# Optimization experiments

Measured on AMD Instinct MI355X. Metric: run time of the kernel, lower is better.

The kernel has to match this reference:

```python
"""One post-norm (DeepNorm) hybrid decoder layer with two parallel causal token mixers.

Each layer: one combined input projection of the residual stream x, whose columns are split into
  * mixer A: DSA-style sparse attention (lightweight ReLU token indexer -> top-k key selection -> gathered softmax attention)
  * mixer B: differential attention (two softmax maps per head, difference weighted by a learned lambda)
  * a Mamba-style SiLU gate path per branch, and one per-channel sigmoid merge gate per branch.
Branch outputs are gated by SiLU(z), lifted to D_MODEL by per-branch projections, merged with sigmoid gates,
sent through one output projection, then x <- LayerNorm(alpha*x + mix). A Gemma-3n style per-layer input
embedding p[i] is then projected, gated by sigmoid(W x) and added. Both mixers add a T5 learned relative
position bias (32 causal log buckets per head, one table shared by all layers).

Inputs: x (BATCH, SEQ, D_MODEL) f32, p (DEPTH, BATCH, SEQ, 256) f32, stacked per-layer weights, shared rel_bias (32, 12).
Output: (BATCH, SEQ, D_MODEL).
"""
import math
import jax, jax.numpy as jnp
from jax import lax

D_MODEL = 1024
BATCH = 1
SEQ = 16384
DEPTH = 1

A_HEADS = 8
A_HEAD_DIM = 64
A_WIDTH = A_HEADS * A_HEAD_DIM
IDX_HEADS = 8
IDX_DIM = 64
TOPK_MAX = 256
B_HEADS = 4
B_QK_DIM = 64
B_V_DIM = 2 * B_QK_DIM
B_WIDTH = B_HEADS * B_V_DIM
N_BUCKETS = 32
MAX_DISTANCE = 128
N_BIAS_HEADS = A_HEADS + B_HEADS
PLE_DIM = 256
Q_BLOCK = 128
LN_EPS = 1e-5
RMS_EPS = 1e-5
DEEPNORM_ALPHA = (2 * DEPTH) ** 0.25
DEEPNORM_BETA = (8 * DEPTH) ** -0.25

IN_SIZES = (
    A_WIDTH, A_WIDTH, A_WIDTH, A_WIDTH,
    IDX_HEADS * IDX_DIM, IDX_DIM, IDX_HEADS,
    B_HEADS * 2 * B_QK_DIM, B_HEADS * 2 * B_QK_DIM,
    B_WIDTH, B_WIDTH,
    D_MODEL, D_MODEL,
)
IN_COLS = sum(IN_SIZES)


def _split_points():
    pts, acc = [], 0
    for s in IN_SIZES[:-1]:
        acc += s
        pts.append(acc)
    return pts


def _layer_norm(x, g, b):
    xf = x.astype(jnp.float32)
    mu = jnp.mean(xf, axis=-1, keepdims=True)
    var = jnp.mean(jnp.square(xf - mu), axis=-1, keepdims=True)
    return ((xf - mu) * lax.rsqrt(var + LN_EPS) * g.astype(jnp.float32) + b.astype(jnp.float32)).astype(x.dtype)


def _rms_norm(x, g):
    xf = x.astype(jnp.float32)
    ms = jnp.mean(jnp.square(xf), axis=-1, keepdims=True)
    return (xf * lax.rsqrt(ms + RMS_EPS) * g.astype(jnp.float32)).astype(x.dtype)


def _rel_bucket(dist):
    """Causal T5 bucket of distance t - s >= 0: 16 exact buckets, 16 log-spaced up to MAX_DISTANCE."""
    n = jnp.maximum(dist, 0)
    max_exact = N_BUCKETS // 2
    nf = jnp.maximum(n, 1).astype(jnp.float32)
    large = max_exact + (jnp.log(nf / max_exact) / math.log(MAX_DISTANCE / max_exact)
                         * (N_BUCKETS - max_exact)).astype(jnp.int32)
    large = jnp.minimum(large, N_BUCKETS - 1)
    return jnp.where(n < max_exact, n, large)


def _blocks(a):
    """[B, S, ...] -> [S / Q_BLOCK, B, Q_BLOCK, ...]"""
    b, s = a.shape[:2]
    return jnp.moveaxis(a.reshape((b, s // Q_BLOCK, Q_BLOCK) + a.shape[2:]), 1, 0)


def _unblocks(a):
    """[S / Q_BLOCK, B, Q_BLOCK, ...] -> [B, S, ...]"""
    a = jnp.moveaxis(a, 0, 1)
    return a.reshape((a.shape[0], a.shape[1] * a.shape[2]) + a.shape[3:])


def _dsa_mixer(q, k, v, qi, ki, wi, bias_by_dist):
    """DSA sparse attention.
    q, k, v: [B, L, HA, DA]; qi: [B, L, HI, DI]; ki: [B, L, DI]; wi: [B, L, HI]; bias_by_dist: [L, HA].
    I[t,s] = sum_h w[t,h] * relu(q_idx[t,h] . k_idx[s]); each query keeps the top-k causal keys
    (shared by all heads) and attends over the gathered keys."""
    L = q.shape[1]
    topk = min(TOPK_MAX, L // 4)
    key_pos = jnp.arange(L)
    t0s = jnp.arange(L // Q_BLOCK) * Q_BLOCK

    def block(args):
        qb, qib, wib, t0 = args
        tq = t0 + jnp.arange(Q_BLOCK)
        dots = jnp.einsum('bqhd,bsd->bqhs', qib, ki).astype(jnp.float32) * (IDX_DIM ** -0.5)
        score = jnp.einsum('bqh,bqhs->bqs', wib.astype(jnp.float32) * (IDX_HEADS ** -0.5), jax.nn.relu(dots))
        causal = key_pos[None, :] <= tq[:, None]
        score = jnp.where(causal[None], score, -jnp.inf)
        _, idx = lax.top_k(score, topk)
        k_sel = jax.vmap(lambda kk, ii: kk[ii])(k, idx)
        v_sel = jax.vmap(lambda vv, ii: vv[ii])(v, idx)
        dist = tq[None, :, None] - idx
        valid = dist >= 0
        bias = bias_by_dist[jnp.maximum(dist, 0)]
        logits = (jnp.einsum('bqhd,bqkhd->bqhk', qb, k_sel).astype(jnp.float32) * (A_HEAD_DIM ** -0.5)
                  + jnp.swapaxes(bias, -1, -2).astype(jnp.float32))
        logits = jnp.where(valid[:, :, None, :], logits, -jnp.inf)
        probs = jax.nn.softmax(logits, axis=-1)
        return jnp.einsum('bqhk,bqkhd->bqhd', probs.astype(v.dtype), v_sel)

    out = lax.map(block, (_blocks(q), _blocks(qi), _blocks(wi), t0s))
    return _unblocks(out)


def _diff_mixer(q, k, v, lam, bias_by_dist):
    """Causal differential attention, swept over 128-query blocks.
    q, k: [B, L, HB, 2, DQ]; v: [B, L, HB, DV]; lam: scalar; bias_by_dist: [L, HB].
    out = (softmax(q1 k1^T + b) - lam * softmax(q2 k2^T + b)) v"""
    L = q.shape[1]
    key_pos = jnp.arange(L)
    t0s = jnp.arange(L // Q_BLOCK) * Q_BLOCK

    def block(args):
        qb, t0 = args
        tq = t0 + jnp.arange(Q_BLOCK)
        dist = tq[:, None] - key_pos[None, :]
        bias = jnp.moveaxis(bias_by_dist[jnp.maximum(dist, 0)], -1, 0)
        logits = (jnp.einsum('bqhmd,bshmd->bhmqs', qb, k).astype(jnp.float32) * (B_QK_DIM ** -0.5)
                  + bias[None, :, None].astype(jnp.float32))
        logits = jnp.where(dist >= 0, logits, -jnp.inf)
        probs = jax.nn.softmax(logits, axis=-1)
        attn = probs[:, :, 0] - lam * probs[:, :, 1]
        return jnp.einsum('bhqs,bshe->bqhe', attn.astype(v.dtype), v)

    out = lax.map(block, (_blocks(q), t0s))
    return _unblocks(out)


def setup_inputs(seed: int = 0) -> dict:
    key = jax.random.key(seed)
    ks = jax.random.split(key, 14)
    f32 = jnp.float32
    x = jax.random.normal(ks[0], (BATCH, SEQ, D_MODEL), f32)
    p = jax.random.normal(ks[1], (DEPTH, BATCH, SEQ, PLE_DIM), f32)
    w_in = jax.random.normal(ks[2], (DEPTH, D_MODEL, IN_COLS), f32) * D_MODEL ** -0.5
    w_pa = jax.random.normal(ks[3], (DEPTH, A_WIDTH, D_MODEL), f32) * A_WIDTH ** -0.5
    w_pb = jax.random.normal(ks[4], (DEPTH, B_WIDTH, D_MODEL), f32) * B_WIDTH ** -0.5
    w_o = jax.random.normal(ks[5], (DEPTH, D_MODEL, D_MODEL), f32) * (D_MODEL ** -0.5 * DEEPNORM_BETA)
    lambda_qk = jax.random.normal(ks[6], (DEPTH, 4, B_QK_DIM), f32) * 0.1
    subln_w = 1.0 + 0.01 * jax.random.normal(ks[7], (DEPTH, B_V_DIM), f32)
    ln_g = 1.0 + 0.01 * jax.random.normal(ks[8], (DEPTH, D_MODEL), f32)
    ln_b = 0.01 * jax.random.normal(ks[9], (DEPTH, D_MODEL), f32)
    w_ple = jax.random.normal(ks[10], (DEPTH, PLE_DIM, D_MODEL), f32) * (PLE_DIM ** -0.5 * 0.5)
    w_ple_gate = jax.random.normal(ks[11], (DEPTH, D_MODEL, D_MODEL), f32) * D_MODEL ** -0.5
    rel_bias = jax.random.normal(ks[12], (N_BUCKETS, N_BIAS_HEADS), f32) * 0.5
    return {"x": x, "p": p, "w_in": w_in, "w_pa": w_pa, "w_pb": w_pb, "w_o": w_o,
            "lambda_qk": lambda_qk, "subln_w": subln_w, "ln_g": ln_g, "ln_b": ln_b,
            "w_ple": w_ple, "w_ple_gate": w_ple_gate, "rel_bias": rel_bias}


def reference(x, p, w_in, w_pa, w_pb, w_o, lambda_qk, subln_w, ln_g, ln_b, w_ple, w_ple_gate, rel_bias):
    b, L, _ = x.shape
    split_pts = _split_points()
    bias_by_dist = rel_bias[_rel_bucket(jnp.arange(L))]
    bias_a = bias_by_dist[:, :A_HEADS]
    bias_b = bias_by_dist[:, A_HEADS:]
    for i in range(DEPTH):
        h = x @ w_in[i]
        (a_q, a_k, a_v, a_z, i_q, i_k, i_w,
         b_q, b_k, b_v, b_z, g_a, g_b) = jnp.split(h, split_pts, axis=-1)

        o_a = _dsa_mixer(a_q.reshape(b, L, A_HEADS, A_HEAD_DIM),
                         a_k.reshape(b, L, A_HEADS, A_HEAD_DIM),
                         a_v.reshape(b, L, A_HEADS, A_HEAD_DIM),
                         i_q.reshape(b, L, IDX_HEADS, IDX_DIM), i_k, i_w, bias_a)
        y_a = o_a.reshape(b, L, A_WIDTH) * jax.nn.silu(a_z)

        lam_init = 0.8 - 0.6 * math.exp(-0.3 * i)
        lq = lambda_qk[i].astype(jnp.float32)
        lam = jnp.exp(jnp.sum(lq[0] * lq[1])) - jnp.exp(jnp.sum(lq[2] * lq[3])) + lam_init
        o_b = _diff_mixer(b_q.reshape(b, L, B_HEADS, 2, B_QK_DIM),
                          b_k.reshape(b, L, B_HEADS, 2, B_QK_DIM),
                          b_v.reshape(b, L, B_HEADS, B_V_DIM), lam, bias_b)
        o_b = _rms_norm(o_b, subln_w[i]) * (1.0 - lam_init)
        y_b = o_b.reshape(b, L, B_WIDTH) * jax.nn.silu(b_z)

        merged = jax.nn.sigmoid(g_a) * (y_a @ w_pa[i]) + jax.nn.sigmoid(g_b) * (y_b @ w_pb[i])
        mix = merged @ w_o[i]

        x = _layer_norm(DEEPNORM_ALPHA * x + mix, ln_g[i], ln_b[i])
        x = x + jax.nn.sigmoid(x @ w_ple_gate[i]) * (p[i] @ w_ple[i])
    return x
```

## Files before the change

### kernel.hip

```cpp
#include <hip/hip_runtime.h>
#include <hip/hip_cooperative_groups.h>
#include <cstdint>
#include <cstdio>

typedef unsigned short bf16_t;
typedef unsigned u32x4 __attribute__((ext_vector_type(4)));
typedef unsigned u32x2 __attribute__((ext_vector_type(2)));

constexpr int L = 16384, DM = 1024, PLE = 256;
constexpr int IN_COLS = 6728;
constexpr int NTOK = 2816;
constexpr int C_AQ = 0, C_AK = 512, C_BQ = 1024, C_BK = 1536, C_IQ = 2048, C_IK = 2560, C_IW = 2624;
constexpr int WT_TOK = 0, WT_VT = 2816, WT_Z = 3840, WT_G = 4864, WT_ROWS = 6912;
constexpr float ALPHA = 1.18920711500272f;
constexpr float LAM_INIT = 0.2f;

constexpr size_t MiB = 1u << 20;
constexpr size_t WS_CTL = 0;
constexpr size_t WS_BT = 512 * 1024;
constexpr size_t WS_WIN = 1 * MiB;
constexpr size_t WS_WPA = 15 * MiB;
constexpr size_t WS_WPB = 16 * MiB;
constexpr size_t WS_WO = 17 * MiB;
constexpr size_t WS_WGT = 19 * MiB;
// ... 308 lines not shown
            for (int s2 = 0; s2 < 2; ++s2) { const int o = 8 * s2; u32x4 w;
                w.x = cvtpk(S[o + 0], S[o + 1]); w.y = cvtpk(S[o + 2], S[o + 3]); w.z = cvtpk(S[o + 4], S[o + 5]); w.w = cvtpk(S[o + 6], S[o + 7]);
                pb[s2] = __builtin_bit_cast(bf16x8, w); }
#pragma unroll
            for (int d = 0; d < NDT; ++d)
#pragma unroll
                for (int s2 = 0; s2 < 2; ++s2) {
                    const bf16x8 vf = *(const LAS bf16x8*)(vb + (32 * d + ql) * KP + (32 * j + 16 * s2 + 8 * hi) * 2);
                    O[d] = __builtin_amdgcn_mfma_f32_32x32x16_bf16(vf, pb[s2], O[d], 0, 0, 0);
                }
            float mxn; AT_ROWMAX(Sn, mxn); AT_RESCALE(mxn);
            S = Sn;
        }
        AT_LSTOREK(k3nn); AT_LSTOREV(cur ^ 1);
        k3 = k3n; mw = mwn;
        __syncthreads();
    }
    for (; kt < NT; ++kt) {
        const int cur = kt & 1, k0 = kt * 64, k3n = (k3 == 2) ? 0 : k3 + 1, k3nn = (k3n == 2) ? 0 : k3n + 1;
        const bool more1 = kt + 1 < NT, more2 = kt + 2 < NT;
        if (more2) AT_GLOADK(kt + 2);
        if (more1) AT_GLOADV(kt + 1);
        u32x2 mwn = {0u, 0u};
        if (MODE == 0 && more1) mwn = *(const u32x2*)(BMP + (size_t)t * 512 + 2 * (kt + 1));
#pragma unroll
        for (int j = 0; j < 2; ++j) {
            const int kj = k0 + 32 * j;
            if (j == 0) { if (kj + 32 <= qw0 + 31) AT_QK(Sn, k3, 1); }
            else        { if (more1 && (kj + 32 <= qw0 + 31)) AT_QK(Sn, k3n, 0); }
            if (kj <= qw0 + 31) {
                const LAS unsigned char* vb = lds + OFF_V + cur * VBYTES;
                const bool nearb = (qw0 - (kj + 31)) < 113;
                float mx = -INFINITY;
                if (nearb) {
#pragma unroll
                    for (int r = 0; r < 16; ++r) {
                        const int key = kj + 16 * (r >> 3) + 8 * hi + (r & 7); const int dist = t - key;
                        const float bb = bias2[dist < 0 ? 0 : (dist > 127 ? 127 : dist)];
                        const float e = dist < 0 ? -INFINITY : fmaf(S[r], CSC, bb);
                        S[r] = e; mx = fmaxf(mx, e);
                    }
                } else {
#pragma unroll
                    for (int r = 0; r < 16; r += 2) mx = __builtin_fmaxf(__builtin_fmaxf(S[r], S[r + 1]), mx);
                    mx = fmaf(mx, CSC, b31);
                }
                mx = fmaxf(mx, __shfl_xor(mx, 32));
                const bool need = mx > m_run + THR;
                if (__any(need)) {
                    const float m_new = need ? mx : m_run;
                    const float alpha = (m_new == m_run) ? 1.f : __builtin_amdgcn_exp2f(m_run - m_new);
                    l_run *= alpha;
#pragma unroll
                    for (int d = 0; d < NDT; ++d)
#pragma unroll
                        for (int r = 0; r < 16; ++r) O[d][r] *= alpha;
                    m_run = m_new;
                }
                if (nearb) {
#pragma unroll
                    for (int r = 0; r < 16; ++r) S[r] = __builtin_amdgcn_exp2f(S[r] - m_run);
                } else {
                    const float nb = b31 - m_run;
#pragma unroll
                    for (int r = 0; r < 16; ++r) S[r] = __builtin_amdgcn_exp2f(fmaf(S[r], CSC, nb));
                }
                if (MODE == 0) {
                    const unsigned w = (j ? mw.y : mw.x) >> (8 * hi);
#pragma unroll
                    for (int r = 0; r < 16; ++r) S[r] = __uint_as_float(__float_as_uint(S[r]) & (unsigned)__builtin_amdgcn_sbfe((int)w, 16 * (r >> 3) + (r & 7), 1));
                }
                float ls0 = 0.f, ls1 = 0.f;
#pragma unroll
                for (int r = 0; r < 16; r += 2) { ls0 += S[r]; ls1 += S[r + 1]; }
                l_run += ls0 + ls1;
                bf16x8 pb[2];
#pragma unroll
                for (int s = 0; s < 2; ++s) { const int o = 8 * s; u32x4 w;
                    w.x = cvtpk(S[o + 0], S[o + 1]); w.y = cvtpk(S[o + 2], S[o + 3]); w.z = cvtpk(S[o + 4], S[o + 5]); w.w = cvtpk(S[o + 6], S[o + 7]);
                    pb[s] = __builtin_bit_cast(bf16x8, w); }
#pragma unroll
                for (int d = 0; d < NDT; ++d)
#pragma unroll
                    for (int s = 0; s < 2; ++s) {
                        const bf16x8 vf = *(const LAS bf16x8*)(vb + (32 * d + ql) * KP + (32 * j + 16 * s + 8 * hi) * 2);
                        O[d] = __builtin_amdgcn_mfma_f32_32x32x16_bf16(vf, pb[s], O[d], 0, 0, 0);
                    }
            }
            S = Sn;
        }
        if (more2) AT_LSTOREK(k3nn);
        if (more1) AT_LSTOREV(cur ^ 1);
        k3 = k3n;
        mw = mwn;
        __syncthreads();
    }
#undef AT_GLOADK
#undef AT_ROWMAX
#undef AT_RESCALE
#undef AT_GLOADV
#undef AT_LSTOREK
#undef AT_LSTOREV
#undef AT_QK
    const float l_tot = l_run + __shfl_xor(l_run, 32);
    const float inv = 1.f / l_tot;
    if (MODE == 0) {
#pragma unroll
        for (int d = 0; d < NDT; ++d)
#pragma unroll
            for (int g = 0; g < 4; ++g) { u32x2 w; w.x = cvtpk(O[d][4 * g] * inv, O[d][4 * g + 1] * inv); w.y = cvtpk(O[d][4 * g + 2] * inv, O[d][4 * g + 3] * inv);
                *(u32x2*)(OAB + (size_t)t * 1024 + h * 64 + 32 * d + 8 * g + 4 * hi) = w; }
    } else {
        LAS float* X = (LAS float*)lds;
        if (map == 1) {
#pragma unroll
            for (int d = 0; d < NDT; ++d)
#pragma unroll
                for (int r = 0; r < 16; ++r) X[(d * 16 + r) * 256 + qw * 64 + lane] = O[d][r] * inv;
        }
        __syncthreads();
        if (map == 0) {
            float ss = 0.f;
#pragma unroll
            for (int d = 0; d < NDT; ++d)
#pragma unroll
                for (int r = 0; r < 16; ++r) { const float v = O[d][r] * inv - lam * X[(d * 16 + r) * 256 + qw * 64 + lane]; O[d][r] = v; ss += v * v; }
            ss += __shfl_xor(ss, 32);
            const float rn = rsqrtf(ss * (1.f / 128.f) + 1e-5f) * (1.f - LAM_INIT);
#pragma unroll
            for (int d = 0; d < NDT; ++d)
#pragma unroll
                for (int g = 0; g < 4; ++g) { const int e0 = 32 * d + 8 * g + 4 * hi; const float4 sw = *(const float4*)(subw + e0);
                    u32x2 w; w.x = cvtpk(O[d][4 * g] * rn * sw.x, O[d][4 * g + 1] * rn * sw.y); w.y = cvtpk(O[d][4 * g + 2] * rn * sw.z, O[d][4 * g + 3] * rn * sw.w);
                    *(u32x2*)(OAB + (size_t)t * 1024 + 512 + h * 128 + e0) = w; }
        }
        __syncthreads();
    }
}
}

namespace idx {
typedef short bf16x8 __attribute__((ext_vector_type(8)));
typedef float f32x4 __attribute__((ext_vector_type(4)));
constexpr int NQ = 16, CAP = 1200, TRIG = CAP - 256, NSL = 19;
constexpr int OFF_CNT = NQ * CAP * 8, OFF_TAU = OFF_CNT + 128, OFF_DUMP = OFF_TAU + 128, IDX_LDS = OFF_DUMP + 8 * 512;
__device__ __forceinline__ unsigned fkey(float f) { const unsigned u = __float_as_uint(f); return (u & 0x80000000u) ? ~u : (u | 0x80000000u); }
__device__ __forceinline__ float keyf(unsigned k) { return __uint_as_float((k & 0x80000000u) ? (k & 0x7fffffffu) : ~k); }
__device__ __forceinline__ int wave_count_ge(const unsigned (&kv)[NSL], unsigned cand) {
    int tot = 0;
#pragma unroll
    for (int i = 0; i < NSL; ++i) tot += __popcll(__ballot(kv[i] >= cand));
    return tot;
}
template <int NB> __device__ __forceinline__ unsigned kth_prefix(const unsigned (&kv)[NSL]) {
    unsigned prefix = 0u;
#pragma unroll 1
    for (int b = 31; b >= 32 - NB; --b) { const unsigned cand = prefix | (1u << b); if (wave_count_ge(kv, cand) >= 256) prefix = cand; }
    return prefix;
}
__device__ __forceinline__ void load_pool(const LAS u32x2* pool, int c, int lane, unsigned (&kv)[NSL], unsigned (&sb)[NSL], unsigned (&kk)[NSL]) {
#pragma unroll
    for (int i = 0; i < NSL; ++i) { const int s = lane + 64 * i; u32x2 e = {0u, 0u}; if (s < c) e = pool[s]; sb[i] = e.x; kk[i] = e.y; kv[i] = (s < c) ? fkey(__uint_as_float(e.x)) : 0u; }
}
__device__ __forceinline__ void prune(LAS unsigned char* lds, int q, int lane) {
    LAS u32x2* pool = (LAS u32x2*)(lds + q * CAP * 8); LAS unsigned* cnt = (LAS unsigned*)(lds + OFF_CNT); LAS float* tau = (LAS float*)(lds + OFF_TAU);
    int c = (int)cnt[q]; c = c > CAP ? CAP : c;
    unsigned kv[NSL], sb[NSL], kk[NSL];
    load_pool(pool, c, lane, kv, sb, kk);
    const unsigned prefix = kth_prefix<17>(kv);
    int base = 0;
#pragma unroll
    for (int i = 0; i < NSL; ++i) { const bool keep = kv[i] >= prefix && prefix != 0u; const unsigned long long m = __ballot(keep);
        const int pos = base + __builtin_amdgcn_mbcnt_hi((unsigned)(m >> 32), __builtin_amdgcn_mbcnt_lo((unsigned)m, 0u));
        if (keep) pool[pos] = (u32x2){sb[i], kk[i]};
        base += __popcll(m); }
    if (lane == 0) { cnt[q] = (unsigned)base; tau[q] = keyf(prefix); }
}
__device__ __forceinline__ void finalize(LAS unsigned char* lds, int q, int lane, unsigned* __restrict__ bmp_row) {
    LAS u32x2* pool = (LAS u32x2*)(lds + q * CAP * 8); LAS unsigned* cnt = (LAS unsigned*)(lds + OFF_CNT);
    int c = (int)cnt[q]; c = c > CAP ? CAP : c;
    unsigned kv[NSL], sb[NSL], kk[NSL];
    load_pool(pool, c, lane, kv, sb, kk);
    unsigned prefix = 0u; int need = 1 << 20;
    if (c > 256) { prefix = kth_prefix<32>(kv); int gt = 0;
#pragma unroll
        for (int i = 0; i < NSL; ++i) gt += __popcll(__ballot(kv[i] > prefix));
        need = 256 - gt; }
    LAS unsigned* row = (LAS unsigned*)pool;
    *(LAS u32x4*)(row + 8 * lane) = (u32x4){0u, 0u, 0u, 0u}; *(LAS u32x4*)(row + 8 * lane + 4) = (u32x4){0u, 0u, 0u, 0u};
    int base = 0;
#pragma unroll
    for (int i = 0; i < NSL; ++i) { const bool valid = (lane + 64 * i) < c; bool sel = valid && kv[i] > prefix; const bool tie = valid && kv[i] == prefix;
        const unsigned long long m = __ballot(tie);
        const int rank = base + __builtin_amdgcn_mbcnt_hi((unsigned)(m >> 32), __builtin_amdgcn_mbcnt_lo((unsigned)m, 0u));
        if (tie && rank < need) sel = true;
        base += __popcll(m);
        if (sel) __hip_atomic_fetch_or(row + (kk[i] >> 5), 1u << (kk[i] & 31), __ATOMIC_RELAXED, __HIP_MEMORY_SCOPE_WORKGROUP); }
    const u32x4 w0 = *(LAS u32x4*)(row + 8 * lane), w1 = *(LAS u32x4*)(row + 8 * lane + 4);
    *(u32x4*)(bmp_row + 8 * lane) = w0; *(u32x4*)(bmp_row + 8 * lane + 4) = w1;
}

__device__ __forceinline__ void index_unit(LAS unsigned char* lds, int qblk, const bf16_t* __restrict__ QK, unsigned* __restrict__ BMP) {
    const int tid = threadIdx.x, lane = tid & 63, wave = __builtin_amdgcn_readfirstlane(tid >> 6), qc = lane & 15, g = lane >> 4;
    const int t = qblk * NQ + qc, NTL = (qblk + 2) >> 1;
    LAS unsigned* cnt = (LAS unsigned*)(lds + OFF_CNT); LAS float* tau = (LAS float*)(lds + OFF_TAU);
    if (tid < NQ) { cnt[tid] = 0u; tau[tid] = -INFINITY; }
    bf16x8 qf[8][2]; float wq[8];
#pragma unroll
    for (int h = 0; h < 8; ++h) {
        wq[h] = bf2f(QK[(size_t)t * NTOK + C_IW + h]) * (0.35355339059327373f * 0.125f);
#pragma unroll
        for (int ks = 0; ks < 2; ++ks) qf[h][ks] = *(const bf16x8*)(QK + (size_t)t * NTOK + C_IQ + h * 64 + 32 * ks + 8 * g);
    }
    const unsigned dump_a = (unsigned)(size_t)(lds + OFF_DUMP + wave * 512 + lane * 8), pool_a = (unsigned)(size_t)(lds + qc * CAP * 8);
    __syncthreads();
    const int nrounds = (NTL + 7) >> 3;
    bf16x8 kf[2][2];
    { const int kt0 = wave < NTL ? wave : 0;
#pragma unroll
      for (int i = 0; i < 2; ++i)
#pragma unroll
          for (int ks = 0; ks < 2; ++ks) kf[i][ks] = *(const bf16x8*)(QK + (size_t)(kt0 * 32 + 16 * i + qc) * NTOK + C_IK + 32 * ks + 8 * g); }
    for (int rd = 0; rd < nrounds; ++rd) {
        const int kt = rd * 8 + wave;
        if (kt < NTL) {
            const int k0 = kt * 32;
            const float tau_l = tau[qc];
            f32x4 sc[2];
#pragma unroll
            for (int i = 0; i < 2; ++i) {
                sc[i] = (f32x4){0.f, 0.f, 0.f, 0.f};
#pragma unroll
                for (int h = 0; h < 8; ++h) {
                    f32x4 acc = {0.f, 0.f, 0.f, 0.f};
                    acc = __builtin_amdgcn_mfma_f32_16x16x32_bf16(kf[i][0], qf[h][0], acc, 0, 0, 0);
                    acc = __builtin_amdgcn_mfma_f32_16x16x32_bf16(kf[i][1], qf[h][1], acc, 0, 0, 0);
#pragma unroll
                    for (int r = 0; r < 4; ++r) sc[i][r] = fmaf(wq[h], fmaxf(acc[r], 0.f), sc[i][r]);
                }
            }
            { const int ktn = (kt + 8 < NTL) ? kt + 8 : kt;
#pragma unroll
              for (int i = 0; i < 2; ++i)
#pragma unroll
                  for (int ks = 0; ks < 2; ++ks) kf[i][ks] = *(const bf16x8*)(QK + (size_t)(ktn * 32 + 16 * i + qc) * NTOK + C_IK + 32 * ks + 8 * g); }
            const int klim = (kt == NTL - 1) ? t : 0x7fffffff;
            int n = 0;
#pragma unroll
            for (int i = 0; i < 2; ++i)
#pragma unroll
                for (int r = 0; r < 4; ++r) { const int key = k0 + 16 * i + 4 * g + r; n += (sc[i][r] >= tau_l && key <= klim) ? 1 : 0; }
            int slot = 0;
            if (n > 0) slot = (int)__hip_atomic_fetch_add(cnt + qc, (unsigned)n, __ATOMIC_RELAXED, __HIP_MEMORY_SCOPE_WORKGROUP);
#pragma unroll
            for (int i = 0; i < 2; ++i)
#pragma unroll
                for (int r = 0; r < 4; ++r) { const int key = k0 + 16 * i + 4 * g + r; const bool pass = sc[i][r] >= tau_l && key <= klim; const bool ok = pass && slot < CAP;
                    const unsigned addr = ok ? pool_a + (unsigned)slot * 8u : dump_a;
                    *(LAS u32x2*)(size_t)addr = (u32x2){__float_as_uint(sc[i][r]), (unsigned)key};
                    slot += pass ? 1 : 0; }
        }
        __syncthreads();
        const bool over = cnt[qc] > (unsigned)TRIG;
        if (__any(over)) {
#pragma unroll 1
            for (int i = 0; i < 2; ++i) { const int q = wave * 2 + i; if (cnt[q] > (unsigned)TRIG) prune(lds, q, lane); }
            __syncthreads();
        }
    }
#pragma unroll 1
    for (int i = 0; i < 2; ++i) { const int q = wave * 2 + i; finalize(lds, q, lane, BMP + (size_t)(qblk * NQ + q) * 512); }
    __syncthreads();
}
}

typedef __attribute__((address_space(1))) unsigned gu32;
#define XB_TMO      128
#define XB_XCNT(j)  (256  + 64 * (j))
#define XB_XSUB(j)  (1280 + 64 * (j))
#define XB_XGEN(j)  (2304 + 64 * (j))
#define XB_TOP      3328
#define XB_TOPGEN   3392
#define XCD_BAR_WORDS 3456
#define XB_SPIN_CAP (1u << 23)

__device__ __forceinline__ unsigned xb_ld(unsigned* p)              { return __hip_atomic_load(p, __ATOMIC_RELAXED, __HIP_MEMORY_SCOPE_AGENT); }
__device__ __forceinline__ unsigned xb_add(unsigned* p, unsigned v) { return __hip_atomic_fetch_add(p, v, __ATOMIC_RELAXED, __HIP_MEMORY_SCOPE_AGENT); }
__device__ __forceinline__ unsigned xb_xcc_id() { return (unsigned)__builtin_amdgcn_s_getreg((3 << 11) | 20) & 0xFu; }
#define XB_SPIN(cond, bar) do { unsigned _sp = 0; while (cond) { __builtin_amdgcn_s_sleep(1); \
    if ((++_sp & 255u) == 0u) { if (xb_ld(&(bar)[XB_TMO])) break; if (_sp > XB_SPIN_CAP) { atomicAdd(&(bar)[XB_TMO], 1u); break; } } } } while (0)

struct XcdBarrier {
    unsigned* bar; unsigned x;
    volatile LAS unsigned* st;
};

__device__ __forceinline__ XcdBarrier xcd_barrier_post(unsigned* bar, volatile LAS unsigned* st) {
    XcdBarrier b; b.bar = bar; b.x = xb_xcc_id(); b.st = st;
    if (threadIdx.x == 0) (void)xb_add(&bar[XB_XCNT(b.x)], 1u);
    return b;
}
__device__ __forceinline__ void xcd_barrier_complete(unsigned* bar, unsigned x, unsigned& nloc, unsigned& nx) {
    const unsigned G = gridDim.x * gridDim.y * gridDim.z;
    unsigned sum, cnt, mine, sp = 0u;
    for (;;) {
        sum = 0u; cnt = 0u; mine = 0u;
#pragma unroll
        for (unsigned j = 0; j < 16; ++j) { const unsigned c = xb_ld(&bar[XB_XCNT(j)]); sum += c; cnt += (c > 0u) ? 1u : 0u; mine = (j == x) ? c : mine; }
        if (sum == G) break;
        __builtin_amdgcn_s_sleep(1);
        if ((++sp & 255u) == 0u) { if (xb_ld(&bar[XB_TMO])) break; if (sp > XB_SPIN_CAP) { atomicAdd(&bar[XB_TMO], 1u); break; } }
    }
    nloc = mine > 0u ? mine : 1u; nx = cnt > 0u ? cnt : 1u;
}

__device__ __forceinline__ void xcd_barrier(const XcdBarrier& b) {
    asm volatile("s_waitcnt vmcnt(0)" ::: "memory");
    __syncthreads();
    if (threadIdx.x == 0) {
        unsigned* bar = b.bar;
        __builtin_amdgcn_s_waitcnt(0);
        unsigned nloc = b.st[0], nx = b.st[1];
        if (nloc == 0u) { xcd_barrier_complete(bar, b.x, nloc, nx); b.st[0] = nloc; b.st[1] = nx; }
        const unsigned old = xb_add(&bar[XB_XSUB(b.x)], 1u);
        const unsigned gen = old / nloc;
        if (old + 1u == (gen + 1u) * nloc) {
            __builtin_amdgcn_fence(__ATOMIC_RELEASE, "agent");
            asm volatile("s_waitcnt vmcnt(0)" ::: "memory");
            const unsigned og = xb_add(&bar[XB_TOP], 1u);
            const unsigned tg = og / nx;
            if (og + 1u == (tg + 1u) * nx) xb_add(&bar[XB_TOPGEN], 1u);
            else XB_SPIN(xb_ld(&bar[XB_TOPGEN]) == tg, bar);
            __builtin_amdgcn_fence(__ATOMIC_ACQUIRE, "agent");
            xb_add(&bar[XB_XGEN(b.x)], 1u);
            asm volatile("s_waitcnt vmcnt(0)" ::: "memory");
        } else {
            XB_SPIN(xb_ld(&bar[XB_XGEN(b.x)]) == gen, bar);
            __builtin_amdgcn_fence(__ATOMIC_ACQUIRE, "agent");
            asm volatile("s_waitcnt vmcnt(0)" ::: "memory");
        }
    }
    __syncthreads();
}

constexpr int NWAVES = 8, NTHREADS = 512;
constexpr int LDS_BYTES = 163840;
enum Phase { PH_PRO = 0, PH_G1 = 1, PH_IDX = 2, PH_ATB = 3, PH_ATA = 4, PH_T1 = 5, PH_T2 = 6, PH_T3 = 7, PH_T4 = 8, PH_T5 = 9, PH_N = 10 };

struct Args {
    const float* x; const float* p; const float* w_in; const float* w_pa; const float* w_pb; const float* w_o; const float* lqk; const float* subw;
    const float* ln_g; const float* ln_b; const float* w_ple; const float* w_gate; const float* rel_bias;
    float* out; unsigned char* ws; int ph_lo, ph_hi;
};

template <int MODE>
__device__ __forceinline__ void p0_transpose_item(const float* __restrict__ W, int K, int ld, int N, bf16_t* __restrict__ WT, LAS float* scr, int item, int lane) {
    const int nblk = N / 32, kb = item / nblk, nb = item % nblk, k0 = 64 * kb, n0 = 32 * nb;
    const int n = n0 + (lane & 31); const int c = MODE == 0 ? n : win_src_col(n);
#pragma unroll 8
    for (int i = 0; i < 32; ++i) { const int kk = 2 * i + (lane >> 5); scr[kk * 33 + (lane & 31)] = (c >= 0) ? W[(size_t)(k0 + kk) * ld + c] : 0.f; }
    asm volatile("s_waitcnt lgkmcnt(0)" ::: "memory");
    const int cc = lane & 7;
#pragma unroll
    for (int j = 0; j < 4; ++j) { const int nn = (lane >> 3) + 8 * j; const LAS float* s = scr + (8 * cc) * 33 + nn;
        u32x4 o; o.x = f2bf(s[0 * 33]) | ((unsigned)f2bf(s[1 * 33]) << 16); o.y = f2bf(s[2 * 33]) | ((unsigned)f2bf(s[3 * 33]) << 16);
        o.z = f2bf(s[4 * 33]) | ((unsigned)f2bf(s[5 * 33]) << 16); o.w = f2bf(s[6 * 33]) | ((unsigned)f2bf(s[7 * 33]) << 16);
        *(u32x4*)(WT + (size_t)(n0 + nn) * K + k0 + 8 * cc) = o; }
    asm volatile("s_waitcnt lgkmcnt(0)" ::: "memory");
}
__device__ __forceinline__ void cvt_rows(const float* __restrict__ src, bf16_t* __restrict__ dst, size_t n4, size_t gtid, size_t gthreads) {
    for (size_t i = gtid; i < n4; i += gthreads) { const float4 v = ((const float4*)src)[i]; u32x2 o; o.x = f2bf(v.x) | ((unsigned)f2bf(v.y) << 16); o.y = f2bf(v.z) | ((unsigned)f2bf(v.w) << 16); ((u32x2*)dst)[i] = o; }
}
__device__ __forceinline__ void ln_row(float* __restrict__ io, const float* __restrict__ g, const float* __restrict__ b, bf16_t* __restrict__ xln, int lane) {
    float4* r = (float4*)io + lane; float4 v[4]; float s = 0.f;
#pragma unroll
    for (int j = 0; j < 4; ++j) { v[j] = r[64 * j]; s += (v[j].x + v[j].y) + (v[j].z + v[j].w); }
#pragma unroll
    for (int o = 1; o < 64; o <<= 1) s += __shfl_xor(s, o);
    const float mean = s * (1.f / 1024.f); float q = 0.f;
#pragma unroll
    for (int j = 0; j < 4; ++j) { v[j].x -= mean; v[j].y -= mean; v[j].z -= mean; v[j].w -= mean; q += (v[j].x * v[j].x + v[j].y * v[j].y) + (v[j].z * v[j].z + v[j].w * v[j].w); }
#pragma unroll
    for (int o = 1; o < 64; o <<= 1) q += __shfl_xor(q, o);
    const float rstd = rsqrtf(q * (1.f / 1024.f) + 1e-5f);
#pragma unroll
    for (int j = 0; j < 4; ++j) {
        const float4 gg = ((const float4*)g)[lane + 64 * j], bb = ((const float4*)b)[lane + 64 * j];
        float4 o; o.x = v[j].x * rstd * gg.x + bb.x; o.y = v[j].y * rstd * gg.y + bb.y; o.z = v[j].z * rstd * gg.z + bb.z; o.w = v[j].w * rstd * gg.w + bb.w;
        r[64 * j] = o; u32x2 w; w.x = f2bf(o.x) | ((unsigned)f2bf(o.y) << 16); w.y = f2bf(o.z) | ((unsigned)f2bf(o.w) << 16);
        ((u32x2*)xln)[lane + 64 * j] = w;
    }
}

__global__ void __launch_bounds__(NTHREADS, 2) mega(Args a) {
    extern __shared__ __attribute__((aligned(16))) unsigned char lds_raw[];
    LAS unsigned char* lds = (LAS unsigned char*)lds_raw;
    const int tid = threadIdx.x, lane = tid & 63, wave = __builtin_amdgcn_readfirstlane(tid >> 6);
    const int G = gridDim.x, bx = blockIdx.x;
    unsigned char* ws = a.ws;
    bf16_t* WIN = (bf16_t*)(ws + WS_WIN); bf16_t* WPA = (bf16_t*)(ws + WS_WPA); bf16_t* WPB = (bf16_t*)(ws + WS_WPB); bf16_t* WO = (bf16_t*)(ws + WS_WO);
    bf16_t* WGT = (bf16_t*)(ws + WS_WGT); bf16_t* WPLE = (bf16_t*)(ws + WS_WPLE); bf16_t* XBF = (bf16_t*)(ws + WS_XBF); bf16_t* PBF = (bf16_t*)(ws + WS_PBF);
    bf16_t* QK = (bf16_t*)(ws + WS_QK); bf16_t* VT = (bf16_t*)(ws + WS_VT); bf16_t* OAB = (bf16_t*)(ws + WS_OAB);
    bf16_t* PLEO = (bf16_t*)(ws + WS_PLEO); bf16_t* Gb = (bf16_t*)(ws + WS_G); bf16_t* MRG = (bf16_t*)(ws + WS_MRG); bf16_t* XLN = (bf16_t*)(ws + WS_XLN);
    float* BT = (float*)(ws + WS_BT);
    const int lo = a.ph_lo, hi = a.ph_hi;
    volatile LAS unsigned* bst = (volatile LAS unsigned*)(lds + LDS_BYTES - 16);
    if (tid < 4) bst[tid] = 0u;
    __syncthreads();
    XcdBarrier bar = xcd_barrier_post((unsigned*)(ws + WS_CTL), bst);
#define IN(k) (lo <= (k) && (k) < hi)
#define SEAM(k) do { if (IN(k) && IN((k) + 1)) { if ((k) == PH_PRO) cooperative_groups::this_grid().sync(); else xcd_barrier(bar); } } while (0)

    if (IN(PH_PRO)) {
        LAS float* scr = (LAS float*)(lds + wave * 16384);
        const int gw = bx * NWAVES + wave, NGW = G * NWAVES;
        constexpr int I_IN = (WT_ROWS / 32) * (1024 / 64), I_PA = 32 * 8, I_O = 32 * 16, I_PLE = 32 * 4;
        constexpr int NITEMS = I_IN + 2 * I_PA + 2 * I_O + I_PLE;
        for (int it = gw; it < NITEMS; it += NGW) {
            int r = it;
            if (r < I_IN) { p0_transpose_item<1>(a.w_in, 1024, IN_COLS, WT_ROWS, WIN, scr, r, lane); continue; } r -= I_IN;
            if (r < I_PA) { p0_transpose_item<0>(a.w_pa, 512, 1024, 1024, WPA, scr, r, lane); continue; } r -= I_PA;
            if (r < I_PA) { p0_transpose_item<0>(a.w_pb, 512, 1024, 1024, WPB, scr, r, lane); continue; } r -= I_PA;
            if (r < I_O) { p0_transpose_item<0>(a.w_o, 1024, 1024, 1024, WO, scr, r, lane); continue; } r -= I_O;
            if (r < I_O) { p0_transpose_item<0>(a.w_gate, 1024, 1024, 1024, WGT, scr, r, lane); continue; } r -= I_O;
            p0_transpose_item<0>(a.w_ple, 256, 1024, 1024, WPLE, scr, r, lane);
// ... 94 lines not shown
```

Before: 2.092 ms.

## Pre-estimate top-k threshold by sampling keys and fold indexer weights into query

The top-k indexer gets a fast path for long query blocks. It scores a strided sample of keys to estimate a threshold near the 40th rank, then runs one filtering pass with that fixed threshold, so the repeated mid-loop pruning goes away. Per-head weights are also folded into a split-bf16 combined query so ReLU can be written as (x+|x|)/2, and finalize uses a smaller register pool with an early exit when the exact rank boundary is found. If the sample threshold gives too few or too many candidates, the block falls back to the original safe path, which redoes the work.

After: 1.869 ms. 1.12x faster.

```diff
diff --git a/kernel.hip b/kernel.hip
--- a/kernel.hip
+++ b/kernel.hip
@@ -484,10 +484,10 @@
     for (int i = 0; i < NSL; ++i) tot += __popcll(__ballot(kv[i] >= cand));
     return tot;
 }
-template <int NB> __device__ __forceinline__ unsigned kth_prefix(const unsigned (&kv)[NSL]) {
+template <int NB> __device__ __forceinline__ unsigned kth_prefix(const unsigned (&kv)[NSL], int rank = 256) {
     unsigned prefix = 0u;
 #pragma unroll 1
-    for (int b = 31; b >= 32 - NB; --b) { const unsigned cand = prefix | (1u << b); if (wave_count_ge(kv, cand) >= 256) prefix = cand; }
+    for (int b = 31; b >= 32 - NB; --b) { const unsigned cand = prefix | (1u << b); if (wave_count_ge(kv, cand) >= rank) prefix = cand; }
     return prefix;
 }
 __device__ __forceinline__ void load_pool(const LAS u32x2* pool, int c, int lane, unsigned (&kv)[NSL], unsigned (&sb)[NSL], unsigned (&kk)[NSL]) {
@@ -508,21 +508,29 @@
         base += __popcll(m); }
     if (lane == 0) { cnt[q] = (unsigned)base; tau[q] = keyf(prefix); }
 }
-__device__ __forceinline__ void finalize(LAS unsigned char* lds, int q, int lane, unsigned* __restrict__ bmp_row) {
-    LAS u32x2* pool = (LAS u32x2*)(lds + q * CAP * 8); LAS unsigned* cnt = (LAS unsigned*)(lds + OFF_CNT);
-    int c = (int)cnt[q]; c = c > CAP ? CAP : c;
-    unsigned kv[NSL], sb[NSL], kk[NSL];
-    load_pool(pool, c, lane, kv, sb, kk);
+template <int NS> __device__ __forceinline__ void finalize_impl(LAS u32x2* pool, int c, int lane, unsigned* __restrict__ bmp_row) {
+    unsigned kv[NS], kk[NS];
+#pragma unroll
+    for (int i = 0; i < NS; ++i) { const int s = lane + 64 * i; u32x2 e = {0u, 0u}; if (s < c) e = pool[s]; kk[i] = e.y; kv[i] = (s < c) ? fkey(__uint_as_float(e.x)) : 0u; }
     unsigned prefix = 0u; int need = 1 << 20;
-    if (c > 256) { prefix = kth_prefix<32>(kv); int gt = 0;
-#pragma unroll
-        for (int i = 0; i < NSL; ++i) gt += __popcll(__ballot(kv[i] > prefix));
-        need = 256 - gt; }
+    if (c > 256) {
+        bool exact = false;
+#pragma unroll 1
+        for (int b = 31; b >= 0 && !exact; --b) { const unsigned cand = prefix | (1u << b); int tot = 0;
+#pragma unroll
+            for (int i = 0; i < NS; ++i) tot += __popcll(__ballot(kv[i] >= cand));
+            if (tot >= 256) { prefix = cand; exact = (tot == 256); } }
+        if (exact) { need = 0; prefix -= 1u; }
+        else { int gt = 0;
+#pragma unroll
+            for (int i = 0; i < NS; ++i) gt += __popcll(__ballot(kv[i] > prefix));
+            need = 256 - gt; }
+    }
     LAS unsigned* row = (LAS unsigned*)pool;
     *(LAS u32x4*)(row + 8 * lane) = (u32x4){0u, 0u, 0u, 0u}; *(LAS u32x4*)(row + 8 * lane + 4) = (u32x4){0u, 0u, 0u, 0u};
     int base = 0;
 #pragma unroll
-    for (int i = 0; i < NSL; ++i) { const bool valid = (lane + 64 * i) < c; bool sel = valid && kv[i] > prefix; const bool tie = valid && kv[i] == prefix;
+    for (int i = 0; i < NS; ++i) { const bool valid = (lane + 64 * i) < c; bool sel = valid && kv[i] > prefix; const bool tie = valid && kv[i] == prefix && need > 0;
         const unsigned long long m = __ballot(tie);
         const int rank = base + __builtin_amdgcn_mbcnt_hi((unsigned)(m >> 32), __builtin_amdgcn_mbcnt_lo((unsigned)m, 0u));
         if (tie && rank < need) sel = true;
@@ -531,8 +539,13 @@
     const u32x4 w0 = *(LAS u32x4*)(row + 8 * lane), w1 = *(LAS u32x4*)(row + 8 * lane + 4);
     *(u32x4*)(bmp_row + 8 * lane) = w0; *(u32x4*)(bmp_row + 8 * lane + 4) = w1;
 }
-
-__device__ __forceinline__ void index_unit(LAS unsigned char* lds, int qblk, const bf16_t* __restrict__ QK, unsigned* __restrict__ BMP) {
+__device__ __forceinline__ void finalize(LAS unsigned char* lds, int q, int lane, unsigned* __restrict__ bmp_row) {
+    LAS u32x2* pool = (LAS u32x2*)(lds + q * CAP * 8); LAS unsigned* cnt = (LAS unsigned*)(lds + OFF_CNT);
+    int c = (int)cnt[q]; c = c > CAP ? CAP : c;
+    if (c <= 768) finalize_impl<12>(pool, c, lane, bmp_row); else finalize_impl<NSL>(pool, c, lane, bmp_row);
+}
+
+__device__ __forceinline__ void index_unit_safe(LAS unsigned char* lds, int qblk, const bf16_t* __restrict__ QK, unsigned* __restrict__ BMP) {
     const int tid = threadIdx.x, lane = tid & 63, wave = __builtin_amdgcn_readfirstlane(tid >> 6), qc = lane & 15, g = lane >> 4;
     const int t = qblk * NQ + qc, NTL = (qblk + 2) >> 1;
     LAS unsigned* cnt = (LAS unsigned*)(lds + OFF_CNT); LAS float* tau = (LAS float*)(lds + OFF_TAU);
@@ -603,6 +616,144 @@
 #pragma unroll 1
     for (int i = 0; i < 2; ++i) { const int q = wave * 2 + i; finalize(lds, q, lane, BMP + (size_t)(qblk * NQ + q) * 512); }
     __syncthreads();
+}
+
+constexpr int SRANK = 40, OFF_FLAG = OFF_DUMP - 16;
+template <int NS> __device__ __forceinline__ unsigned sample_rank(const LAS u32x2* pool, int c, int lane) {
+    unsigned kv[NS];
+#pragma unroll
+    for (int i = 0; i < NS; ++i) { const int s = lane + 64 * i; kv[i] = (s < c) ? fkey(__uint_as_float(pool[s < c ? s : 0].x)) : 0u; }
+    unsigned prefix = 0u;
+#pragma unroll 1
+    for (int b = 31; b >= 15; --b) { const unsigned cand = prefix | (1u << b); int tot = 0;
+#pragma unroll
+        for (int i = 0; i < NS; ++i) tot += __popcll(__ballot(kv[i] >= cand));
+        if (tot >= SRANK) prefix = cand; }
+    return prefix;
+}
+__device__ __forceinline__ f32x4 score_tile(const bf16x8 (&kf)[2], const bf16x8 (&qf)[8][2], const bf16x8 (&qb)[2][2], const float (&wh)[8]) {
+    f32x4 sc = {0.f, 0.f, 0.f, 0.f};
+#pragma unroll
+    for (int p = 0; p < 2; ++p) {
+        sc = __builtin_amdgcn_mfma_f32_16x16x32_bf16(kf[0], qb[p][0], sc, 0, 0, 0);
+        sc = __builtin_amdgcn_mfma_f32_16x16x32_bf16(kf[1], qb[p][1], sc, 0, 0, 0);
+    }
+#pragma unroll
+    for (int h = 0; h < 8; ++h) {
+        f32x4 acc = {0.f, 0.f, 0.f, 0.f};
+        acc = __builtin_amdgcn_mfma_f32_16x16x32_bf16(kf[0], qf[h][0], acc, 0, 0, 0);
+        acc = __builtin_amdgcn_mfma_f32_16x16x32_bf16(kf[1], qf[h][1], acc, 0, 0, 0);
+#pragma unroll
+        for (int r = 0; r < 4; ++r) sc[r] = fmaf(wh[h], __builtin_fabsf(acc[r]), sc[r]);
+    }
+    return sc;
+}
+__device__ __forceinline__ bool index_unit_fast(LAS unsigned char* lds, int qblk, const bf16_t* __restrict__ QK, unsigned* __restrict__ BMP) {
+    const int tid = threadIdx.x, lane = tid & 63, wave = __builtin_amdgcn_readfirstlane(tid >> 6), qc = lane & 15, g = lane >> 4;
+    const int t = qblk * NQ + qc, NTL = (qblk + 2) >> 1;
+    LAS unsigned* cnt = (LAS unsigned*)(lds + OFF_CNT); LAS float* tau = (LAS float*)(lds + OFF_TAU); LAS unsigned* flag = (LAS unsigned*)(lds + OFF_FLAG);
+    if (tid < NQ) { cnt[tid] = 0u; tau[tid] = -INFINITY; }
+    if (tid == 0) flag[0] = 0u;
+    bf16x8 qf[8][2], qb[2][2]; float wh[8];
+    {   float qs[2][8];
+#pragma unroll
+        for (int ks = 0; ks < 2; ++ks)
+#pragma unroll
+            for (int e = 0; e < 8; ++e) qs[ks][e] = 0.f;
+#pragma unroll
+        for (int h = 0; h < 8; ++h) {
+            wh[h] = bf2f(QK[(size_t)t * NTOK + C_IW + h]) * (0.5f * 0.35355339059327373f * 0.125f);
+#pragma unroll
+            for (int ks = 0; ks < 2; ++ks) { qf[h][ks] = *(const bf16x8*)(QK + (size_t)t * NTOK + C_IQ + h * 64 + 32 * ks + 8 * g);
+#pragma unroll
+                for (int e = 0; e < 8; ++e) qs[ks][e] = fmaf(wh[h], bf2f((bf16_t)qf[h][ks][e]), qs[ks][e]); }
+        }
+#pragma unroll
+        for (int ks = 0; ks < 2; ++ks)
+#pragma unroll
+            for (int e = 0; e < 8; ++e) { const bf16_t hi16 = f2bf(qs[ks][e]); qb[0][ks][e] = (short)hi16; qb[1][ks][e] = (short)f2bf(qs[ks][e] - bf2f(hi16)); }
+    }
+    const unsigned dump_a = (unsigned)(size_t)(lds + OFF_DUMP + wave * 512 + lane * 8), pool_a = (unsigned)(size_t)(lds + qc * CAP * 8);
+    __syncthreads();
+    if (qblk >= 64) {
+        const int nst = (qblk + 15) >> 4;
+        for (int st = wave; st < nst; st += 8) {
+            const int j = 16 * st + qc; const int srow = (j < qblk) ? 16 * j + 8 : 8;
+            bf16x8 kf[2];
+#pragma unroll
+            for (int ks = 0; ks < 2; ++ks) kf[ks] = *(const bf16x8*)(QK + (size_t)srow * NTOK + C_IK + 32 * ks + 8 * g);
+            const f32x4 sc = score_tile(kf, qf, qb, wh);
+            int n = 0;
+#pragma unroll
+            for (int r = 0; r < 4; ++r) n += (16 * st + 4 * g + r < qblk) ? 1 : 0;
+            int slot = 0;
+            if (n > 0) slot = (int)__hip_atomic_fetch_add(cnt + qc, (unsigned)n, __ATOMIC_RELAXED, __HIP_MEMORY_SCOPE_WORKGROUP);
+#pragma unroll
+            for (int r = 0; r < 4; ++r) { const bool ok = (16 * st + 4 * g + r < qblk) && slot < CAP;
+                const unsigned addr = ok ? pool_a + (unsigned)slot * 8u : dump_a;
+                *(LAS u32x2*)(size_t)addr = (u32x2){__float_as_uint(sc[r]), 0u}; slot += ok ? 1 : 0; }
+        }
+        __syncthreads();
+#pragma unroll 1
+        for (int i = 0; i < 2; ++i) { const int q = wave * 2 + i; int c = (int)cnt[q]; c = c > CAP ? CAP : c;
+            const LAS u32x2* pool = (const LAS u32x2*)(lds + q * CAP * 8);
+            unsigned prefix;
+            if (c <= 512) prefix = sample_rank<8>(pool, c, lane); else prefix = sample_rank<16>(pool, c, lane);
+            if (lane == 0) { tau[q] = prefix ? keyf(prefix) : -INFINITY; cnt[q] = 0u; } }
+        __syncthreads();
+    }
+    const float tau_l = tau[qc];
+    bf16x8 kf[2][2];
+    { const int kt0 = wave < NTL ? wave : 0;
+#pragma unroll
+      for (int i = 0; i < 2; ++i)
+#pragma unroll
+          for (int ks = 0; ks < 2; ++ks) kf[i][ks] = *(const bf16x8*)(QK + (size_t)(kt0 * 32 + 16 * i + qc) * NTOK + C_IK + 32 * ks + 8 * g); }
+    for (int kt = wave; kt < NTL; kt += 8) {
+        const int k0 = kt * 32;
+        f32x4 sc[2];
+#pragma unroll
+        for (int i = 0; i < 2; ++i) sc[i] = score_tile(kf[i], qf, qb, wh);
+        { const int ktn = (kt + 8 < NTL) ? kt + 8 : kt;
+#pragma unroll
+          for (int i = 0; i < 2; ++i)
+#pragma unroll
+              for (int ks = 0; ks < 2; ++ks) kf[i][ks] = *(const bf16x8*)(QK + (size_t)(ktn * 32 + 16 * i + qc) * NTOK + C_IK + 32 * ks + 8 * g); }
+        const int klim = (kt == NTL - 1) ? t : 0x7fffffff;
+        int n = 0;
+#pragma unroll
+        for (int i = 0; i < 2; ++i)
+#pragma unroll
+            for (int r = 0; r < 4; ++r) { const int key = k0 + 16 * i + 4 * g + r; n += (sc[i][r] >= tau_l && key <= klim) ? 1 : 0; }
+        if (__any(n > 0)) {
+            int slot = 0;
+            if (n > 0) slot = (int)__hip_atomic_fetch_add(cnt + qc, (unsigned)n, __ATOMIC_RELAXED, __HIP_MEMORY_SCOPE_WORKGROUP);
+#pragma unroll
+            for (int i = 0; i < 2; ++i)
+#pragma unroll
+                for (int r = 0; r < 4; ++r) { const int key = k0 + 16 * i + 4 * g + r; const bool pass = sc[i][r] >= tau_l && key <= klim; const bool ok = pass && slot < CAP;
+                    const unsigned addr = ok ? pool_a + (unsigned)slot * 8u : dump_a;
+                    *(LAS u32x2*)(size_t)addr = (u32x2){__float_as_uint(sc[i][r]), (unsigned)key};
+                    slot += pass ? 1 : 0; }
+        }
+    }
+    __syncthreads();
+    {
+        const unsigned c = cnt[qc]; const unsigned want = (unsigned)(t + 1 < 256 ? t + 1 : 256);
+        const bool bad = (c < want) || (c > (unsigned)CAP);
+        if (__any(bad)) { if (lane == 0) flag[0] = 1u; }
+    }
+    __syncthreads();
+    const bool redo = flag[0] != 0u;
+    if (!redo) {
+#pragma unroll 1
+        for (int i = 0; i < 2; ++i) { const int q = wave * 2 + i; finalize(lds, q, lane, BMP + (size_t)(qblk * NQ + q) * 512); }
+    }
+    __syncthreads();
+    return redo;
+}
+__device__ __forceinline__ void index_unit(LAS unsigned char* lds, int qblk, const bf16_t* __restrict__ QK, unsigned* __restrict__ BMP) {
+    if (index_unit_fast(lds, qblk, QK, BMP)) index_unit_safe(lds, qblk, QK, BMP);
 }
 }
 
```
